# Optimization experiments

Hardware: AMD Instinct MI355X
Metric: run time of the kernel (lower is better)

The kernel has to match this reference:

```python
"""Hybrid chunk-causal streaming encoder trunk (4 layers).

Each layer: RMSNorm -> ONE combined input projection whose columns are split among
(a) a chunked gMLP spatial-gating mixer (4 head groups, 128-position blocks,
    block-causal at the 64-frame streaming-chunk granularity),
(b) an HGRN2 gated linear recurrence with state expansion (4 heads, 128x128 state,
    learned layer-wise forget lower bound, chunkwise form),
(c) two per-channel sigmoid merge gates (one per branch).
Each branch is projected to D_MODEL, gated, summed, then one output projection and a
residual add. Then RMSNorm -> gated ConvFFN (causal depthwise conv, width 3) ->
residual add. A final RMSNorm closes the trunk.

Input  x: (BATCH, SEQ, D_MODEL) float32
Output  : (BATCH, SEQ, D_MODEL)
"""
import jax, jax.numpy as jnp
from jax import lax

D_MODEL = 1024
BATCH = 2
SEQ = 8192
DEPTH = 4

CHUNK = 64
GM_BLOCK = 128
GM_HEADS = 4
GM_HEAD_DIM = 128
GM_DIM = GM_HEADS * GM_HEAD_DIM
HG_HEADS = 4
HG_DK = 128
HG_DV = 128
HG_FDIM = HG_HEADS * HG_DK
HG_IDIM = HG_HEADS * HG_DV
N_BRANCH = 2
D_FF = 2816
CONV_W = 3
EPS = 1e-6
TINY = 1e-30
LB_MAX = 0.999
IN_SIZES = (GM_DIM, GM_DIM, HG_FDIM, HG_FDIM, HG_IDIM, HG_IDIM, N_BRANCH * D_MODEL)
IN_COLS = 2 * GM_DIM + 2 * HG_FDIM + 2 * HG_IDIM + N_BRANCH * D_MODEL


def _split_cols(z, sizes):
    outs, start = [], 0
    for s in sizes:
        outs.append(z[..., start:start + s])
        start += s
    return outs


def _rmsnorm(x, g):
    xf = x.astype(jnp.float32)
    r = lax.rsqrt(jnp.mean(xf * xf, axis=-1, keepdims=True) + EPS)
    return (xf * r).astype(x.dtype) * g


def _layernorm(x, g, b):
    xf = x.astype(jnp.float32)
    mu = jnp.mean(xf, axis=-1, keepdims=True)
    var = jnp.mean(jnp.square(xf - mu), axis=-1, keepdims=True)
    return ((xf - mu) * lax.rsqrt(var + EPS)).astype(x.dtype) * g + b


def _gmlp_branch(u, v, ln_g, ln_b, ws, bs):
    B, S, _ = v.shape
    nb = S // GM_BLOCK
    v = _layernorm(v, ln_g, ln_b)
    vb = v.reshape(B, nb, GM_BLOCK, GM_HEADS, GM_HEAD_DIM)
    pos = jnp.arange(GM_BLOCK) // CHUNK
    mask = pos[:, None] >= pos[None, :]
    w = jnp.where(mask[None], ws, 0.0).astype(v.dtype)
    mixed = jnp.einsum('hij,bnjhd->bnihd', w, vb) + bs.T[None, None, :, :, None]
    return u * mixed.reshape(B, S, GM_DIM)


def _hgrn2_chunk_step(state, inp):
    q, k, g, v = inp
    C = q.shape[2]
    G = jnp.cumsum(g, axis=2)
    causal = jnp.tril(jnp.ones((C, C), dtype=bool))[None, None, :, :, None]
    diff = G[:, :, :, None, :] - G[:, :, None, :, :]
    decay = jnp.where(causal, jnp.exp(jnp.minimum(diff, 0.0)), 0.0)
    A = jnp.einsum('bhid,bhijd,bhjd->bhij', q, decay, k)
    o = jnp.einsum('bhij,bhje->bhie', A, v) + jnp.einsum('bhid,bhde->bhie', q * jnp.exp(G), state)
    G_last = G[:, :, -1:, :]
    state = jnp.exp(G_last[:, :, 0, :])[..., None] * state + \
        jnp.einsum('bhjd,bhje->bhde', k * jnp.exp(G_last - G), v)
    return state, o


def _hgrn2_branch(q, f, i, og, lb, norm_g):
    B, S, _ = q.shape
    nc = S // CHUNK
    out_dtype = i.dtype
    qf = jax.nn.silu(q.astype(jnp.float32))
    ff = f.astype(jnp.float32)
    lb = jnp.clip(lb.astype(jnp.float32), 0.0, LB_MAX)
    forget = lb + (1.0 - lb) * jax.nn.sigmoid(ff)
    g_log = jnp.log(jnp.maximum(forget, TINY))
    k = (1.0 - lb) * jax.nn.sigmoid(-ff)
    vf = i.astype(jnp.float32)

    def to_chunks(t, d):
        return t.reshape(B, nc, CHUNK, HG_HEADS, d).transpose(1, 0, 3, 2, 4)

    xs = (to_chunks(qf, HG_DK), to_chunks(k, HG_DK), to_chunks(g_log, HG_DK), to_chunks(vf, HG_DV))
    s0 = jnp.zeros((B, HG_HEADS, HG_DK, HG_DV), jnp.float32)
    _, o = lax.scan(_hgrn2_chunk_step, s0, xs)
    o = o.transpose(1, 0, 3, 2, 4).reshape(B, S, HG_HEADS, HG_DV).astype(out_dtype)
    o = _rmsnorm(o, norm_g) * jax.nn.silu(og.reshape(B, S, HG_HEADS, HG_DV))
    return o.reshape(B, S, HG_IDIM)


def _conv_ffn(h, w_up, conv_w, conv_b, w_down):
    S = h.shape[1]
    z = h @ w_up
    zp = jnp.pad(z, ((0, 0), (CONV_W - 1, 0), (0, 0)))
    zc = conv_b + sum(zp[:, t:t + S, :] * conv_w[t] for t in range(CONV_W))
    gate, val = zc[..., :D_FF], zc[..., D_FF:]
    return (jax.nn.silu(gate) * val) @ w_down


def setup_inputs(seed: int = 0) -> dict:
    key = jax.random.key(seed)
    ks = jax.random.split(key, 20)
    f32 = jnp.float32

    def nrm(k, shape, scale):
        return jax.random.normal(k, shape, f32) * scale

    return {
        "x": nrm(ks[0], (BATCH, SEQ, D_MODEL), 1.0),
        "mix_norm": 1.0 + nrm(ks[1], (DEPTH, D_MODEL), 0.05),
        "w_in": nrm(ks[2], (DEPTH, D_MODEL, IN_COLS), D_MODEL ** -0.5),
        "gm_ln_g": 1.0 + nrm(ks[3], (DEPTH, GM_DIM), 0.05),
        "gm_ln_b": nrm(ks[4], (DEPTH, GM_DIM), 0.02),
        "gm_ws": nrm(ks[5], (DEPTH, GM_HEADS, GM_BLOCK, GM_BLOCK), GM_BLOCK ** -0.5),
        "gm_bs": 1.0 + nrm(ks[6], (DEPTH, GM_HEADS, GM_BLOCK), 0.1),
        "hg_lb_logits": nrm(ks[7], (DEPTH, HG_FDIM), 0.5),
        "hg_norm_g": 1.0 + nrm(ks[8], (DEPTH, HG_DV), 0.05),
        "w_br_gm": nrm(ks[9], (DEPTH, GM_DIM, D_MODEL), GM_DIM ** -0.5),
        "w_br_hg": nrm(ks[10], (DEPTH, HG_IDIM, D_MODEL), HG_IDIM ** -0.5),
        "w_out": nrm(ks[11], (DEPTH, D_MODEL, D_MODEL), D_MODEL ** -0.5),
        "ffn_norm": 1.0 + nrm(ks[12], (DEPTH, D_MODEL), 0.05),
        "w_up": nrm(ks[13], (DEPTH, D_MODEL, 2 * D_FF), D_MODEL ** -0.5),
        "conv_w": nrm(ks[14], (DEPTH, CONV_W, 2 * D_FF), CONV_W ** -0.5),
        "conv_b": nrm(ks[15], (DEPTH, 2 * D_FF), 0.02),
        "w_down": nrm(ks[16], (DEPTH, D_FF, D_MODEL), D_FF ** -0.5),
        "final_norm": 1.0 + nrm(ks[17], (D_MODEL,), 0.05),
    }


def reference(x, mix_norm, w_in, gm_ln_g, gm_ln_b, gm_ws, gm_bs, hg_lb_logits, hg_norm_g,
              w_br_gm, w_br_hg, w_out, ffn_norm, w_up, conv_w, conv_b, w_down, final_norm):
    p = jax.nn.softmax(hg_lb_logits.astype(jnp.float32), axis=0)
    lower_bounds = jnp.cumsum(p, axis=0) - p[0:1]
    for l in range(DEPTH):
        h = _rmsnorm(x, mix_norm[l])
        z = h @ w_in[l]
        u, v, q, f, i, og, gates = _split_cols(z, IN_SIZES)
        a = _gmlp_branch(jax.nn.gelu(u, approximate=False), jax.nn.gelu(v, approximate=False),
                         gm_ln_g[l], gm_ln_b[l], gm_ws[l], gm_bs[l])
        b = _hgrn2_branch(q, f, i, og, lower_bounds[l], hg_norm_g[l])
        gate_a, gate_b = gates[..., :D_MODEL], gates[..., D_MODEL:]
        y = jax.nn.sigmoid(gate_a) * (a @ w_br_gm[l]) + jax.nn.sigmoid(gate_b) * (b @ w_br_hg[l])
        x = x + y @ w_out[l]
        h = _rmsnorm(x, ffn_norm[l])
        x = x + _conv_ffn(h, w_up[l], conv_w[l], conv_b[l], w_down[l])
    return _rmsnorm(x, final_norm)
```

## Files before the change

kernel.hip:

```cpp
#include <hip/hip_runtime.h>
#include <hip/hip_cooperative_groups.h>
#include <cstdio>
#include <cstdint>
namespace cg = cooperative_groups;
namespace pg8 {
#define PG8_LAS __attribute__((address_space(3)))
typedef unsigned short bf16_t;
typedef short bf16x8 __attribute__((ext_vector_type(8)));
typedef float f32x4 __attribute__((ext_vector_type(4)));
typedef unsigned u32x4 __attribute__((ext_vector_type(4)));
constexpr int BM = 256, BK = 64, HALF = 128, HTB = HALF * BK * 2  , STAGE_BYTES = 8 * HTB, NXCD = 8, WGM = 8;

__host__ __device__ __forceinline__ int lds_byte(int r, int c) { const int st = (r >> 4) * 2 + (c >> 5), rr = r & 15, cc = c & 31, ob = rr * 64 + cc * 2; return st * 1024 + (ob ^ (((ob >> 9) & 1) << 5)); }
__host__ __device__ __forceinline__ void stage_rc(int b, int& R, int& C) { const int st = b / 1024, sb = b % 1024, swz = sb ^ (((sb >> 9) & 1) << 5); R = (st >> 1) * 16 + swz / 64; C = (st & 1) * 32 + (swz % 64) / 2; }
__host__ __device__ __forceinline__ int perm32(int rho) { const int n = rho >> 4, i = rho & 15; return 8 * (i >> 2) + 4 * n + (i & 3); }

struct Unit { int pm, pn; };
struct Gemm { const bf16_t* A; const bf16_t* Bt; int M, N, K; };

struct StaticOrder {
    int nM, nN, nwg, G, c;
    __host__ __device__ void init(int M, int N, int G_, int c_) { nM = M / BM; nN = N / BM; nwg = nM * nN; G = G_; c = c_; }
    __host__ __device__ bool next(int i, Unit& u) const {
        const long L = (long)i * G + c; if (L >= nwg) return false;
// ... 204 lines not shown
    const f32x4* p = (const f32x4*)(ssq + (size_t)row * 16); const f32x4 s = (p[0] + p[1]) + (p[2] + p[3]);
    return rsqrtf(((s.x + s.y) + (s.z + s.w)) * (1.f / 1024.f) + EPS);
}

struct EpiIn {
    static constexpr bool PERM = true, AFTER_DRAIN = false;
    bf16_t *U, *V, *Q, *KK, *I, *OG, *GT; float* GL; const float* ssq; const float* lb;
    template <int SEG> __device__ __forceinline__ void body(const f32x4 (&acc)[2][2][4][2], const Unit& u, int wr, int wc, int fr, int fq) const {
        const int row0 = u.pm * 256 + wr * 64 + fr, pn = u.pn;
        bf16_t* base; int ldc, colt;
        if (SEG == 6) { base = GT; ldc = 2048; colt = (pn - 12) * 256; }
        else { ldc = 512; colt = (pn & 1) * 256; base = SEG == 0 ? U : SEG == 1 ? V : SEG == 2 ? Q : SEG == 3 ? KK : SEG == 4 ? I : OG; }
        const int col0 = colt + wc * 32 + 8 * fq;
#pragma unroll
        for (int ai = 0; ai < 2; ++ai)
#pragma unroll
            for (int m = 0; m < 4; ++m) {
                const int row = row0 + ai * 128 + m * 16; const float r = rowscale(ssq, row);
#pragma unroll
                for (int bj = 0; bj < 2; ++bj) {
                    const int c = col0 + bj * 128;
                    f32x4 v0 = acc[ai][bj][m][0] * r, v1 = acc[ai][bj][m][1] * r;
                    float o[8] = {v0[0], v0[1], v0[2], v0[3], v1[0], v1[1], v1[2], v1[3]};
                    if (SEG == 0 || SEG == 1) {
#pragma unroll
                        for (int e = 0; e < 8; e += 2) { f32x2 g = pg8::gelu_pk((f32x2){o[e], o[e + 1]}); o[e] = g.x; o[e + 1] = g.y; }
                    } else if (SEG == 2 || SEG == 5) {
#pragma unroll
                        for (int e = 0; e < 8; ++e) o[e] = silu(o[e]);
                    } else if (SEG == 6) {
#pragma unroll
                        for (int e = 0; e < 8; ++e) o[e] = sigm(o[e]);
                    } else if (SEG == 3) {
                        const f32x4 l0 = *(const f32x4*)(lb + c), l1 = *(const f32x4*)(lb + c + 4);
                        const float lbv[8] = {l0[0], l0[1], l0[2], l0[3], l1[0], l1[1], l1[2], l1[3]};
                        float g2[8];
#pragma unroll
                        for (int e = 0; e < 8; ++e) {
                            const float f = fminf(fmaxf(o[e], -80.f), 80.f);
                            const float ex = fexp2(-LOG2E * f), sg = frcp(1.f + ex);
                            const float fg = lbv[e] + (1.f - lbv[e]) * sg;
                            g2[e] = __builtin_amdgcn_logf(fmaxf(fg, 1e-30f));
                            o[e] = (1.f - lbv[e]) * (ex * sg);
                        }
                        float* gp = GL + (size_t)row * 512 + c;
                        *(f32x4*)gp = (f32x4){g2[0], g2[1], g2[2], g2[3]}; *(f32x4*)(gp + 4) = (f32x4){g2[4], g2[5], g2[6], g2[7]};
                    }
                    u32x4 w; w.x = pk2(o[0], o[1]); w.y = pk2(o[2], o[3]); w.z = pk2(o[4], o[5]); w.w = pk2(o[6], o[7]);
                    *(u32x4*)(base + (size_t)row * ldc + c) = w;
                }
                asm volatile("" ::: "memory");
            }
    }
    __device__ __forceinline__ void operator()(const f32x4 (&acc)[2][2][4][2], const Unit& u, int wr, int wc, int fr, int fq) const {
        const int seg = u.pn < 12 ? (u.pn >> 1) : 6;
        switch (seg) {
            case 0: body<0>(acc, u, wr, wc, fr, fq); break;
            case 1: body<1>(acc, u, wr, wc, fr, fq); break;
            case 2: body<2>(acc, u, wr, wc, fr, fq); break;
            case 3: body<3>(acc, u, wr, wc, fr, fq); break;
            case 4: body<4>(acc, u, wr, wc, fr, fq); break;
            case 5: body<5>(acc, u, wr, wc, fr, fq); break;
            default: body<6>(acc, u, wr, wc, fr, fq); break;
        }
    }
};
template <bool ADD> struct EpiBr {
    static constexpr bool PERM = true, AFTER_DRAIN = false;
    bf16_t* Y; const bf16_t* GT; int goff;
    __device__ __forceinline__ void operator()(const f32x4 (&acc)[2][2][4][2], const Unit& u, int wr, int wc, int fr, int fq) const {
        const int row0 = u.pm * 256 + wr * 64 + fr, col0 = u.pn * 256 + wc * 32 + 8 * fq;
#pragma unroll
        for (int ai = 0; ai < 2; ++ai)
#pragma unroll
            for (int m = 0; m < 4; ++m) {
                const int row = row0 + ai * 128 + m * 16;
#pragma unroll
                for (int bj = 0; bj < 2; ++bj) {
                    const int c = col0 + bj * 128;
                    float g[8]; unpack8(*(const u32x4*)(GT + (size_t)row * 2048 + goff + c), g);
                    const f32x4 v0 = acc[ai][bj][m][0], v1 = acc[ai][bj][m][1];
                    float o[8] = {v0[0] * g[0], v0[1] * g[1], v0[2] * g[2], v0[3] * g[3], v1[0] * g[4], v1[1] * g[5], v1[2] * g[6], v1[3] * g[7]};
                    bf16_t* yp = Y + (size_t)row * 1024 + c;
                    if (ADD) { float y[8]; unpack8(*(const u32x4*)yp, y);
#pragma unroll
                        for (int e = 0; e < 8; ++e) o[e] += y[e]; }
                    u32x4 w; w.x = pk2(o[0], o[1]); w.y = pk2(o[2], o[3]); w.z = pk2(o[4], o[5]); w.w = pk2(o[6], o[7]);
                    *(u32x4*)yp = w;
                }
                asm volatile("" ::: "memory");
            }
    }
};
struct EpiRes {
    static constexpr bool PERM = false, AFTER_DRAIN = false;
    float* x; bf16_t* xn; const float* g; float* ssq;
    __device__ __forceinline__ void operator()(const f32x4 (&acc)[2][2][4][2], const Unit& u, int wr, int wc, int fr, int fq) const {
        const int row0 = u.pm * 256 + wr * 64 + fr, col0 = u.pn * 256 + wc * 32 + 4 * fq;
#pragma unroll
        for (int ai = 0; ai < 2; ++ai)
#pragma unroll
            for (int m = 0; m < 4; ++m) {
                const int row = row0 + ai * 128 + m * 16; float ss = 0.f;
#pragma unroll
                for (int bj = 0; bj < 2; ++bj)
#pragma unroll
                    for (int n = 0; n < 2; ++n) {
                        const int c = col0 + bj * 128 + n * 16;
                        float* xp = x + (size_t)row * 1024 + c;
                        f32x4 xo = *(const f32x4*)xp; xo = xo + acc[ai][bj][m][n]; *(f32x4*)xp = xo;
                        ss += (xo[0] * xo[0] + xo[1] * xo[1]) + (xo[2] * xo[2] + xo[3] * xo[3]);
                        const f32x4 gv = *(const f32x4*)(g + c);
                        u32x2 w; w.x = pk2(xo[0] * gv[0], xo[1] * gv[1]); w.y = pk2(xo[2] * gv[2], xo[3] * gv[3]);
                        *(u32x2*)(xn + (size_t)row * 1024 + c) = w;
                    }
                ss += __shfl_xor(ss, 16); ss += __shfl_xor(ss, 32);
                if (fq == 0) ssq[(size_t)row * 16 + u.pn * 4 + wc] = ss;
                asm volatile("" ::: "memory");
            }
    }
};
struct EpiZ {
    static constexpr bool PERM = true, AFTER_DRAIN = false;
    bf16_t* Z; const float* ssq;
    __device__ __forceinline__ void operator()(const f32x4 (&acc)[2][2][4][2], const Unit& u, int wr, int wc, int fr, int fq) const {
        const int row0 = u.pm * 256 + wr * 64 + fr, col0 = u.pn * 256 + wc * 32 + 8 * fq;
#pragma unroll
        for (int ai = 0; ai < 2; ++ai)
#pragma unroll
            for (int m = 0; m < 4; ++m) {
                const int row = row0 + ai * 128 + m * 16; const float r = rowscale(ssq, row);
#pragma unroll
                for (int bj = 0; bj < 2; ++bj) {
                    const f32x4 v0 = acc[ai][bj][m][0] * r, v1 = acc[ai][bj][m][1] * r;
                    u32x4 w; w.x = pk2(v0[0], v0[1]); w.y = pk2(v0[2], v0[3]); w.z = pk2(v1[0], v1[1]); w.w = pk2(v1[2], v1[3]);
                    *(u32x4*)(Z + (size_t)row * NUP + col0 + bj * 128) = w;
                }
                asm volatile("" ::: "memory");
            }
    }
};

__device__ __forceinline__ void transpose_item(const float* W, int K, int N, bf16_t* WT, LAS float* scr, int item, int lane) {
    const int nblk = N / 32, kb = item / nblk, nb = item % nblk, k0 = 64 * kb, n0 = 32 * nb;
#pragma unroll 8
    for (int i = 0; i < 32; ++i) { const int kk = 2 * i + (lane >> 5); scr[kk * 33 + (lane & 31)] = W[(size_t)(k0 + kk) * N + n0 + (lane & 31)]; }
    asm volatile("s_waitcnt lgkmcnt(0)" ::: "memory");
    const int c = lane & 7;
#pragma unroll
    for (int j = 0; j < 4; ++j) { const int n = (lane >> 3) + 8 * j; const LAS float* s = scr + (8 * c) * 33 + n;
        u32x4 o; o.x = pk2(s[0 * 33], s[1 * 33]); o.y = pk2(s[2 * 33], s[3 * 33]); o.z = pk2(s[4 * 33], s[5 * 33]); o.w = pk2(s[6 * 33], s[7 * 33]);
        *(u32x4*)(WT + (size_t)(n0 + n) * K + k0 + 8 * c) = o; }
    asm volatile("s_waitcnt lgkmcnt(0)" ::: "memory");
}
__device__ __forceinline__ void convert_set(const Args& a, LAS unsigned char* lds, int set, int l) {
    const int tid = opaque_tid(), lane = tid & 63, wave = tid >> 6;
    LAS float* scr = (LAS float*)(lds + wave * 16384);
    const int gw = blockIdx.x * 8 + wave, NGW = gridDim.x * 8;
    unsigned char* ws = a.ws;
    if (set == 0) {
        constexpr int I0 = (D / 64) * (INC / 32), I1 = (512 / 64) * (D / 32), I3 = (D / 64) * (D / 32), NI = I0 + 2 * I1 + I3;
        for (int it = gw; it < NI; it += NGW) {
            int r = it;
            if (r < I0) { transpose_item(a.w_in + (size_t)l * D * INC, D, INC, (bf16_t*)(ws + WS_WIN), scr, r, lane); continue; } r -= I0;
            if (r < I1) { transpose_item(a.w_br_gm + (size_t)l * 512 * D, 512, D, (bf16_t*)(ws + WS_WGM), scr, r, lane); continue; } r -= I1;
            if (r < I1) { transpose_item(a.w_br_hg + (size_t)l * 512 * D, 512, D, (bf16_t*)(ws + WS_WHG), scr, r, lane); continue; } r -= I1;
            transpose_item(a.w_out + (size_t)l * D * D, D, D, (bf16_t*)(ws + WS_WOUT), scr, r, lane);
        }
    } else {
        constexpr int I0 = (D / 64) * (NUP / 32), I1 = (DFF / 64) * (D / 32), NI = I0 + I1;
        for (int it = gw; it < NI; it += NGW) {
            int r = it;
            if (r < I0) { transpose_item(a.w_up + (size_t)l * D * NUP, D, NUP, (bf16_t*)(ws + WS_WUP), scr, r, lane); continue; } r -= I0;
            transpose_item(a.w_down + (size_t)l * DFF * D, DFF, D, (bf16_t*)(ws + WS_WDN), scr, r, lane);
        }
    }
}

constexpr int LDQ = 136, LDV = 72, LDG = 132;
__device__ __forceinline__ bf16x8 ldfrag(const LAS bf16_t* base, int ld, int fr, int fq, int k0) { return *(const LAS bf16x8*)(base + fr * ld + k0 + fq * 8); }
#define MMA16(xf, yf, acc) __builtin_amdgcn_mfma_f32_16x16x32_bf16((xf), (yf), (acc), 0, 0, 0)

__device__ __forceinline__ void gmlp_unit(const Args& a, LAS unsigned char* lds, int unit, int l) {
    const int tid = opaque_tid(), lane = tid & 63, w = tid >> 6, fr = lane & 15, fq = lane >> 4;
    const int h = unit & 3, blk = (unit >> 2) & 63, b = unit >> 8;
    const size_t r0 = (size_t)b * SEQ + (size_t)blk * 128;
    LAS bf16_t* Vt = (LAS bf16_t*)lds;
    LAS bf16_t* Wl = Vt + 128 * LDQ;
    const bf16_t* Vg = (const bf16_t*)(a.ws + WS_V); bf16_t* Ug = (bf16_t*)(a.ws + WS_U);
    const float* lng = a.gm_ln_g + l * 512; const float* lnb = a.gm_ln_b + l * 512;
    for (int rr = 0; rr < 16; ++rr) {
        const int j = w * 16 + rr;
        float x[8]; unpack8(*(const u32x4*)(Vg + (r0 + j) * 512 + lane * 8), x);
        float s = ((x[0] + x[1]) + (x[2] + x[3])) + ((x[4] + x[5]) + (x[6] + x[7]));
        const float mean = wave_sum(s) * (1.f / 512.f);
        float q = 0.f;
#pragma unroll
        for (int e = 0; e < 8; ++e) { x[e] -= mean; q += x[e] * x[e]; }
        const float rstd = rsqrtf(wave_sum(q) * (1.f / 512.f) + EPS);
        if ((lane >> 4) == h) {
            const int d0 = (lane & 15) * 8, cg0 = h * 128 + d0;
#pragma unroll
            for (int e = 0; e < 8; ++e) Vt[(d0 + e) * LDQ + j] = (bf16_t)f2bf(x[e] * rstd * lng[cg0 + e] + lnb[cg0 + e]);
        }
    }
    const float* wsrc = a.gm_ws + (size_t)(l * 4 + h) * 16384;
#pragma unroll
    for (int it = 0; it < 8; ++it) {
        const int idx = it * 512 + tid, i = idx >> 5, j4 = (idx & 31) * 4;
        f32x4 wv = *(const f32x4*)(wsrc + i * 128 + j4);
        if ((i >> 6) < (j4 >> 6)) wv = (f32x4){0.f, 0.f, 0.f, 0.f};
        u32x2 o; o.x = pk2(wv[0], wv[1]); o.y = pk2(wv[2], wv[3]);
        *(LAS u32x2*)(Wl + i * LDQ + j4) = o;
    }
    __syncthreads();
    bf16x8 af[4];
#pragma unroll
    for (int ks = 0; ks < 4; ++ks) af[ks] = ldfrag(Wl + (w * 16) * LDQ, LDQ, fr, fq, ks * 32);
    const int i = w * 16 + fr; const float bias = a.gm_bs[(l * 4 + h) * 128 + i];
#pragma unroll
    for (int dt = 0; dt < 8; ++dt) {
        f32x4 acc = {0.f, 0.f, 0.f, 0.f};
#pragma unroll
        for (int ks = 0; ks < 4; ++ks) acc = MMA16(ldfrag(Vt + (dt * 16) * LDQ, LDQ, fr, fq, ks * 32), af[ks], acc);
        bf16_t* up = Ug + (r0 + i) * 512 + h * 128 + dt * 16 + 4 * fq;
        const u32x2 uu = *(const u32x2*)up;
        u32x2 o; o.x = pk2(bf2f(uu.x & 0xffffu) * (acc[0] + bias), bf2f(uu.x >> 16) * (acc[1] + bias));
        o.y = pk2(bf2f(uu.y & 0xffffu) * (acc[2] + bias), bf2f(uu.y >> 16) * (acc[3] + bias));
        *(u32x2*)up = o;
    }
    __syncthreads();
}

__device__ __forceinline__ void hg1_unit(const Args& a, LAS unsigned char* lds, int unit) {
    const int tid = opaque_tid(), lane = tid & 63, w = tid >> 6, fr = lane & 15, fq = lane >> 4;
    const int c = unit & 127, bh = unit >> 7, h = bh & 3, b = bh >> 2;
    const size_t r0 = (size_t)b * SEQ + (size_t)c * 64;
    LAS float* Gs = (LAS float*)lds;
    LAS float* Tot = Gs + 64 * LDG;
    LAS bf16_t* Vt = (LAS bf16_t*)(lds + 64 * LDG * 4 + 2048);
    LAS bf16_t* Kt = Vt + 128 * LDV;
    float* GLg = (float*)(a.ws + WS_GL); const bf16_t* Ig = (const bf16_t*)(a.ws + WS_I); const bf16_t* Kg = (const bf16_t*)(a.ws + WS_KK);
    const int d = tid & 127, sg = tid >> 7;
    float* gp = GLg + (r0 + sg * 16) * 512 + h * 128 + d;
    float g[16];
#pragma unroll
    for (int j = 0; j < 16; ++j) g[j] = gp[(size_t)j * 512];
#pragma unroll
    for (int j = 1; j < 16; ++j) g[j] += g[j - 1];
    Tot[sg * 128 + d] = g[15];
#pragma unroll
    for (int it = 0; it < 2; ++it) {
        const int idx = it * 512 + tid, j = idx >> 4, e0 = (idx & 15) * 8;
        const u32x4 raw = *(const u32x4*)(Ig + (r0 + j) * 512 + h * 128 + e0);
        const unsigned rw[4] = {raw.x, raw.y, raw.z, raw.w};
#pragma unroll
        for (int e = 0; e < 8; ++e) Vt[(e0 + e) * LDV + j] = (bf16_t)((rw[e >> 1] >> ((e & 1) * 16)) & 0xffffu);
    }
    __syncthreads();
    float off = 0.f;
#pragma unroll
    for (int s = 0; s < 3; ++s) off += (s < sg) ? Tot[s * 128 + d] : 0.f;
#pragma unroll
    for (int j = 0; j < 16; ++j) { g[j] += off; gp[(size_t)j * 512] = g[j]; Gs[(sg * 16 + j) * LDG + d] = g[j]; }
    __syncthreads();
#pragma unroll
    for (int it = 0; it < 2; ++it) {
        const int idx = it * 512 + tid, j = idx >> 4, d0 = (idx & 15) * 8;
        float kv[8]; unpack8(*(const u32x4*)(Kg + (r0 + j) * 512 + h * 128 + d0), kv);
#pragma unroll
        for (int e = 0; e < 8; ++e) Kt[(d0 + e) * LDV + j] = (bf16_t)f2bf(kv[e] * fexp2(Gs[63 * LDG + d0 + e] - Gs[j * LDG + d0 + e]));
    }
    if (tid < 128) ((float*)(a.ws + WS_DEC))[(size_t)unit * 128 + tid] = fexp2(Gs[63 * LDG + tid]);
    __syncthreads();
    bf16x8 af[2];
#pragma unroll
    for (int ks = 0; ks < 2; ++ks) af[ks] = ldfrag(Vt + (w * 16) * LDV, LDV, fr, fq, ks * 32);
    float* STg = (float*)(a.ws + WS_ST) + (size_t)unit * 16384;
#pragma unroll
    for (int dt = 0; dt < 8; ++dt) {
        f32x4 acc = {0.f, 0.f, 0.f, 0.f};
#pragma unroll
        for (int ks = 0; ks < 2; ++ks) acc = MMA16(ldfrag(Kt + (dt * 16) * LDV, LDV, fr, fq, ks * 32), af[ks], acc);
        *(f32x4*)(STg + (w * 16 + fr) * 128 + dt * 16 + 4 * fq) = acc;
    }
    __syncthreads();
}

__device__ __forceinline__ void hg_scan(const Args& a) {
    float* ST = (float*)(a.ws + WS_ST); const float* DEC = (const float*)(a.ws + WS_DEC);
    for (int idx = blockIdx.x * 512 + opaque_tid(); idx < 8 * 16384; idx += gridDim.x * 512) {
        const int bh = idx >> 14, ed = idx & 16383, d = ed & 127;
        float* p = ST + (size_t)bh * 128 * 16384 + ed; const float* dc = DEC + (size_t)bh * 128 * 128 + d;
        float S = 0.f;
#pragma unroll 8
        for (int c = 0; c < 128; ++c) { const float u = p[(size_t)c * 16384]; const float dec = dc[c * 128]; p[(size_t)c * 16384] = S; S = dec * S + u; }
    }
}

__device__ __forceinline__ void hg3_unit(const Args& a, LAS unsigned char* lds, int unit, int l) {
    const int tid = opaque_tid(), lane = tid & 63, w = tid >> 6, fr = lane & 15, fq = lane >> 4;
    const int c = unit & 127, bh = unit >> 7, h = bh & 3, b = bh >> 2;
    const size_t r0 = (size_t)b * SEQ + (size_t)c * 64;
    LAS float* Gs = (LAS float*)lds;
    LAS bf16_t* Qs = (LAS bf16_t*)(lds + 64 * LDG * 4);
    LAS bf16_t* Ks = Qs + 64 * LDQ;
    LAS bf16_t* Vt = Ks + 64 * LDQ;
    LAS bf16_t* As = Vt + 128 * LDV;
    LAS bf16_t* Sts = As + 64 * LDV;
    const float* GLg = (const float*)(a.ws + WS_GL); const bf16_t* Ig = (const bf16_t*)(a.ws + WS_I);
    const bf16_t* Qg = (const bf16_t*)(a.ws + WS_Q); const bf16_t* Kg = (const bf16_t*)(a.ws + WS_KK);
    const float* STg = (const float*)(a.ws + WS_ST) + (size_t)unit * 16384;
#pragma unroll
    for (int it = 0; it < 4; ++it) {
        const int idx = it * 512 + tid, j = idx >> 5, d4 = (idx & 31) * 4;
        *(LAS f32x4*)(Gs + j * LDG + d4) = *(const f32x4*)(GLg + (r0 + j) * 512 + h * 128 + d4);
    }
#pragma unroll
    for (int it = 0; it < 2; ++it) {
        const int idx = it * 512 + tid, j = idx >> 4, d0 = (idx & 15) * 8;
        *(LAS u32x4*)(Qs + j * LDQ + d0) = *(const u32x4*)(Qg + (r0 + j) * 512 + h * 128 + d0);
        *(LAS u32x4*)(Ks + j * LDQ + d0) = *(const u32x4*)(Kg + (r0 + j) * 512 + h * 128 + d0);
        const u32x4 raw = *(const u32x4*)(Ig + (r0 + j) * 512 + h * 128 + d0);
        const unsigned rw[4] = {raw.x, raw.y, raw.z, raw.w};
#pragma unroll
        for (int e = 0; e < 8; ++e) Vt[(d0 + e) * LDV + j] = (bf16_t)((rw[e >> 1] >> ((e & 1) * 16)) & 0xffffu);
    }
#pragma unroll
    for (int it = 0; it < 8; ++it) {
        const int idx = it * 512 + tid, e = idx >> 5, d4 = (idx & 31) * 4;
        const f32x4 s = *(const f32x4*)(STg + e * 128 + d4);
        u32x2 o; o.x = pk2(s[0], s[1]); o.y = pk2(s[2], s[3]);
        *(LAS u32x2*)(Sts + e * LDQ + d4) = o;
    }
    __syncthreads();
    {
        const int il = lane >> 4, jg = lane & 15;
#pragma unroll 1
        for (int gi = 0; gi < 2; ++gi) {
            const int g = gi ? 15 - w : w, i = 4 * g + il, nj = ((4 * g + 3) >> 4) + 1;
            float ac[4] = {0.f, 0.f, 0.f, 0.f};
#pragma unroll 2
            for (int d0 = 0; d0 < 128; d0 += 8) {
                float qv[8]; unpack8(*(const LAS u32x4*)(Qs + i * LDQ + d0), qv);
                const f32x4 gi0 = *(const LAS f32x4*)(Gs + i * LDG + d0), gi1 = *(const LAS f32x4*)(Gs + i * LDG + d0 + 4);
                const float giv[8] = {gi0[0], gi0[1], gi0[2], gi0[3], gi1[0], gi1[1], gi1[2], gi1[3]};
#pragma unroll
                for (int jj = 0; jj < 4; ++jj) {
                    if (jj < nj) {
                        const int j = jj * 16 + jg;
                        float kv[8]; unpack8(*(const LAS u32x4*)(Ks + j * LDQ + d0), kv);
                        const f32x4 gj0 = *(const LAS f32x4*)(Gs + j * LDG + d0), gj1 = *(const LAS f32x4*)(Gs + j * LDG + d0 + 4);
                        const float gjv[8] = {gj0[0], gj0[1], gj0[2], gj0[3], gj1[0], gj1[1], gj1[2], gj1[3]};
#pragma unroll
                        for (int e = 0; e < 8; ++e) ac[jj] += (qv[e] * kv[e]) * fexp2(fminf(giv[e] - gjv[e], 0.f));
                    }
                }
            }
#pragma unroll
            for (int jj = 0; jj < 4; ++jj) { const int j = jj * 16 + jg; As[i * LDV + j] = (bf16_t)f2bf((jj < nj && j <= i) ? ac[jj] : 0.f); }
        }
    }
    __syncthreads();
#pragma unroll
    for (int it = 0; it < 2; ++it) {
        const int idx = it * 512 + tid, j = idx >> 4, d0 = (idx & 15) * 8;
        float qv[8]; unpack8(*(const LAS u32x4*)(Qs + j * LDQ + d0), qv);
        const f32x4 g0 = *(const LAS f32x4*)(Gs + j * LDG + d0), g1 = *(const LAS f32x4*)(Gs + j * LDG + d0 + 4);
        u32x4 o; o.x = pk2(qv[0] * fexp2(g0[0]), qv[1] * fexp2(g0[1])); o.y = pk2(qv[2] * fexp2(g0[2]), qv[3] * fexp2(g0[3]));
        o.z = pk2(qv[4] * fexp2(g1[0]), qv[5] * fexp2(g1[1])); o.w = pk2(qv[6] * fexp2(g1[2]), qv[7] * fexp2(g1[3]));
        *(LAS u32x4*)(Qs + j * LDQ + d0) = o;
    }
    __syncthreads();
    {
        const int it = w & 3, eb = (w >> 2) * 4;
        bf16x8 af[2], qf[4];
#pragma unroll
        for (int ks = 0; ks < 2; ++ks) af[ks] = ldfrag(As + (it * 16) * LDV, LDV, fr, fq, ks * 32);
#pragma unroll
        for (int ks = 0; ks < 4; ++ks) qf[ks] = ldfrag(Qs + (it * 16) * LDQ, LDQ, fr, fq, ks * 32);
#pragma unroll
        for (int t = 0; t < 4; ++t) {
            const int et = eb + t; f32x4 acc = {0.f, 0.f, 0.f, 0.f};
#pragma unroll
            for (int ks = 0; ks < 2; ++ks) acc = MMA16(ldfrag(Vt + (et * 16) * LDV, LDV, fr, fq, ks * 32), af[ks], acc);
#pragma unroll
            for (int ks = 0; ks < 4; ++ks) acc = MMA16(ldfrag(Sts + (et * 16) * LDQ, LDQ, fr, fq, ks * 32), qf[ks], acc);
            *(LAS f32x4*)(Gs + (it * 16 + fr) * LDG + et * 16 + 4 * fq) = acc;
        }
    }
    __syncthreads();
    {
        bf16_t* OGg = (bf16_t*)(a.ws + WS_OG);
        const f32x2 ng = *(const f32x2*)(a.hg_norm_g + l * 128 + 2 * lane);
#pragma unroll
        for (int rr = 0; rr < 8; ++rr) {
            const int i = w * 8 + rr;
            const f32x2 o = *(const LAS f32x2*)(Gs + i * LDG + 2 * lane);
            const float r = rsqrtf(wave_sum(o.x * o.x + o.y * o.y) * (1.f / 128.f) + EPS);
            unsigned* op = (unsigned*)(OGg + (r0 + i) * 512 + h * 128 + 2 * lane);
            const unsigned og = *op;
            *op = pk2(o.x * r * ng.x * bf2f(og & 0xffffu), o.y * r * ng.y * bf2f(og >> 16));
        }
    }
    __syncthreads();
}

__device__ __forceinline__ void conv_act(const Args& a, int l) {
    const bf16_t* Z = (const bf16_t*)(a.ws + WS_Z); bf16_t* AC = (bf16_t*)(a.ws + WS_AC);
    const float* cw = a.conv_w + (size_t)l * 3 * NUP; const float* cb = a.conv_b + (size_t)l * NUP;
    constexpr int CCH = DFF / 8, NITEM = (M / 8) * CCH;
    for (int item = blockIdx.x * 512 + opaque_tid(); item < NITEM; item += gridDim.x * 512) {
        const int cc = item % CCH, rb = item / CCH, c = cc * 8, m0 = rb * 8, t0 = m0 & (SEQ - 1);
        float wg[3][8], wv[3][8], bg[8], bv[8];
#pragma unroll
        for (int t = 0; t < 3; ++t) {
            const f32x4 x0 = *(const f32x4*)(cw + t * NUP + c), x1 = *(const f32x4*)(cw + t * NUP + c + 4);
            const f32x4 y0 = *(const f32x4*)(cw + t * NUP + DFF + c), y1 = *(const f32x4*)(cw + t * NUP + DFF + c + 4);
#pragma unroll
            for (int e = 0; e < 4; ++e) { wg[t][e] = x0[e]; wg[t][4 + e] = x1[e]; wv[t][e] = y0[e]; wv[t][4 + e] = y1[e]; }
        }
        { const f32x4 x0 = *(const f32x4*)(cb + c), x1 = *(const f32x4*)(cb + c + 4), y0 = *(const f32x4*)(cb + DFF + c), y1 = *(const f32x4*)(cb + DFF + c + 4);
#pragma unroll
          for (int e = 0; e < 4; ++e) { bg[e] = x0[e]; bg[4 + e] = x1[e]; bv[e] = y0[e]; bv[4 + e] = y1[e]; } }
        float g2[8], g1[8], v2[8], v1[8];
        if (t0 == 0) {
#pragma unroll
            for (int e = 0; e < 8; ++e) { g2[e] = 0.f; g1[e] = 0.f; v2[e] = 0.f; v1[e] = 0.f; }
        } else {
            unpack8(*(const u32x4*)(Z + (size_t)(m0 - 2) * NUP + c), g2); unpack8(*(const u32x4*)(Z + (size_t)(m0 - 1) * NUP + c), g1);
            unpack8(*(const u32x4*)(Z + (size_t)(m0 - 2) * NUP + DFF + c), v2); unpack8(*(const u32x4*)(Z + (size_t)(m0 - 1) * NUP + DFF + c), v1);
        }
#pragma unroll
        for (int r = 0; r < 8; ++r) {
            float g0[8], v0[8];
            unpack8(*(const u32x4*)(Z + (size_t)(m0 + r) * NUP + c), g0); unpack8(*(const u32x4*)(Z + (size_t)(m0 + r) * NUP + DFF + c), v0);
            float o[8];
#pragma unroll
            for (int e = 0; e < 8; ++e) {
                const float zg = bg[e] + wg[0][e] * g2[e] + wg[1][e] * g1[e] + wg[2][e] * g0[e];
                const float zv = bv[e] + wv[0][e] * v2[e] + wv[1][e] * v1[e] + wv[2][e] * v0[e];
                o[e] = silu(zg) * zv;
                g2[e] = g1[e]; g1[e] = g0[e]; v2[e] = v1[e]; v1[e] = v0[e];
            }
            u32x4 w; w.x = pk2(o[0], o[1]); w.y = pk2(o[2], o[3]); w.z = pk2(o[4], o[5]); w.w = pk2(o[6], o[7]);
            *(u32x4*)(AC + (size_t)(m0 + r) * DFF + c) = w;
        }
    }
}

__device__ __forceinline__ void prologue(const Args& a, LAS unsigned char* lds) {
    const int tid = opaque_tid(), lane = tid & 63, wave = tid >> 6;
    if (blockIdx.x == 0) {
        float* LB = (float*)(a.ws + WS_LB);
        for (int c = tid; c < 512; c += 512) {
            const float x0 = a.hg_lb[c], x1 = a.hg_lb[512 + c], x2 = a.hg_lb[1024 + c], x3 = a.hg_lb[1536 + c];
            const float mx = fmaxf(fmaxf(x0, x1), fmaxf(x2, x3));
            const float e0 = __expf(x0 - mx), e1 = __expf(x1 - mx), e2 = __expf(x2 - mx), e3 = __expf(x3 - mx), inv = 1.f / (e0 + e1 + e2 + e3);
            const float p1 = e1 * inv, p2 = e2 * inv, p3 = e3 * inv;
            LB[c] = 0.f; LB[512 + c] = fminf(fmaxf(p1, 0.f), 0.999f); LB[1024 + c] = fminf(fmaxf(p1 + p2, 0.f), 0.999f); LB[1536 + c] = fminf(fmaxf(p1 + p2 + p3, 0.f), 0.999f);
        }
    }
    convert_set(a, lds, 0, 0);
    convert_set(a, lds, 1, 0);
    const int gw = blockIdx.x * 8 + wave, NGW = gridDim.x * 8;
    bf16_t* XN = (bf16_t*)(a.ws + WS_XN); float* ssq = (float*)(a.ws + WS_SSQ);
    for (int m = gw; m < M; m += NGW) {
        const f32x4* xr = (const f32x4*)(a.x + (size_t)m * D) + lane; f32x4* orow = (f32x4*)(a.out + (size_t)m * D) + lane;
        const f32x4* gr = (const f32x4*)a.mix_norm + lane; u32x2* xnr = (u32x2*)(XN + (size_t)m * D) + lane;
        float s = 0.f;
#pragma unroll
        for (int j = 0; j < 4; ++j) { const f32x4 v = xr[64 * j], g = gr[64 * j]; orow[64 * j] = v; s += (v.x * v.x + v.y * v.y) + (v.z * v.z + v.w * v.w);
            u32x2 o; o.x = pk2(v.x * g.x, v.y * g.y); o.y = pk2(v.z * g.z, v.w * g.w); xnr[64 * j] = o; }
        s = wave_sum(s);
        if (lane < 16) ssq[(size_t)m * 16 + lane] = lane == 0 ? s : 0.f;
    }
}
__device__ __forceinline__ void final_norm(const Args& a) {
    const int tid = opaque_tid(), lane = tid & 63, wave = tid >> 6;
    const int gw = blockIdx.x * 8 + wave, NGW = gridDim.x * 8;
    const float* ssq = (const float*)(a.ws + WS_SSQ);
    for (int m = gw; m < M; m += NGW) {
        const float r = rowscale(ssq, m);
        f32x4* orow = (f32x4*)(a.out + (size_t)m * D) + lane; const f32x4* gr = (const f32x4*)a.final_norm + lane;
#pragma unroll
        for (int j = 0; j < 4; ++j) { const f32x4 v = orow[64 * j], g = gr[64 * j]; orow[64 * j] = (f32x4){v.x * r * g.x, v.y * r * g.y, v.z * r * g.z, v.w * r * g.w}; }
    }
}

#define XB_TMO      128
#define XB_XCNT(j)  (256  + 64 * (j))
#define XB_XSUB(j)  (1280 + 64 * (j))
#define XB_XGEN(j)  (2304 + 64 * (j))
#define XB_TOP      3328
#define XB_TOPGEN   3392
#define XCD_BAR_WORDS 3456
#define XB_SPIN_CAP (1u << 18)

__device__ __forceinline__ unsigned xb_ld(unsigned* p)              { return __hip_atomic_load(p, __ATOMIC_RELAXED, __HIP_MEMORY_SCOPE_AGENT); }
__device__ __forceinline__ unsigned xb_add(unsigned* p, unsigned v) { return __hip_atomic_fetch_add(p, v, __ATOMIC_RELAXED, __HIP_MEMORY_SCOPE_AGENT); }
__device__ __forceinline__ unsigned xb_xcc_id() { return (unsigned)__builtin_amdgcn_s_getreg((3 << 11) | 20) & 0xFu; }
#define XB_SPIN(cond, bar) do { unsigned _sp = 0; while (cond) { __builtin_amdgcn_s_sleep(1); \
    if ((++_sp & 255u) == 0u) { if (xb_ld(&(bar)[XB_TMO])) break; if (_sp > XB_SPIN_CAP) { atomicAdd(&(bar)[XB_TMO], 1u); break; } } } } while (0)

struct XcdBarrier {
    unsigned* bar; unsigned x;
    volatile LAS unsigned* st;
};

__device__ __forceinline__ XcdBarrier xcd_barrier_post(unsigned* bar, volatile LAS unsigned* st) {
    XcdBarrier b; b.bar = bar; b.x = xb_xcc_id(); b.st = st;
    if (threadIdx.x == 0) (void)xb_add(&bar[XB_XCNT(b.x)], 1u);
    return b;
}
__device__ __forceinline__ void xcd_barrier_complete(unsigned* bar, unsigned x, unsigned& nloc, unsigned& nx) {
    const unsigned G = gridDim.x * gridDim.y * gridDim.z;
    unsigned sum, cnt, mine, sp = 0u;
    for (;;) {
        sum = 0u; cnt = 0u; mine = 0u;
#pragma unroll
        for (unsigned j = 0; j < 16; ++j) { const unsigned c = xb_ld(&bar[XB_XCNT(j)]); sum += c; cnt += (c > 0u) ? 1u : 0u; mine = (j == x) ? c : mine; }
        if (sum == G) break;
        __builtin_amdgcn_s_sleep(1);
        if ((++sp & 255u) == 0u) { if (xb_ld(&bar[XB_TMO])) break; if (sp > XB_SPIN_CAP) { atomicAdd(&bar[XB_TMO], 1u); break; } }
    }
    nloc = mine > 0u ? mine : 1u; nx = cnt > 0u ? cnt : 1u;
}

__device__ __forceinline__ void xcd_barrier(const XcdBarrier& b) {
    asm volatile("s_waitcnt vmcnt(0)" ::: "memory");
    __syncthreads();
    if (threadIdx.x == 0) {
        unsigned* bar = b.bar;
        __builtin_amdgcn_s_waitcnt(0);
        unsigned nloc = b.st[0], nx = b.st[1];
        if (nloc == 0u) { xcd_barrier_complete(bar, b.x, nloc, nx); b.st[0] = nloc; b.st[1] = nx; }
        const unsigned old = xb_add(&bar[XB_XSUB(b.x)], 1u);
        const unsigned gen = old / nloc;
        if (old + 1u == (gen + 1u) * nloc) {
            __builtin_amdgcn_fence(__ATOMIC_RELEASE, "agent");
            asm volatile("s_waitcnt vmcnt(0)" ::: "memory");
            const unsigned og = xb_add(&bar[XB_TOP], 1u);
            const unsigned tg = og / nx;
            if (og + 1u == (tg + 1u) * nx) xb_add(&bar[XB_TOPGEN], 1u);
            else XB_SPIN(xb_ld(&bar[XB_TOPGEN]) == tg, bar);
            __builtin_amdgcn_fence(__ATOMIC_ACQUIRE, "agent");
            xb_add(&bar[XB_XGEN(b.x)], 1u);
            asm volatile("s_waitcnt vmcnt(0)" ::: "memory");
        } else {
            XB_SPIN(xb_ld(&bar[XB_XGEN(b.x)]) == gen, bar);
            __builtin_amdgcn_fence(__ATOMIC_ACQUIRE, "agent");
            asm volatile("s_waitcnt vmcnt(0)" ::: "memory");
        }
    }
    __syncthreads();
}

__global__ void __launch_bounds__(512, 2) trunk_fwd(Args a) {
    extern __shared__ __attribute__((aligned(16))) unsigned char lds_raw[];
    LAS unsigned char* lds = (LAS unsigned char*)lds_raw;
    cg::grid_group grid = cg::this_grid();
    if (threadIdx.x < 64) ((LAS unsigned*)(lds + 131072 + 256))[threadIdx.x] = 0u;
    __syncthreads();
    XcdBarrier bar = xcd_barrier_post((unsigned*)a.ws + 4096, (volatile LAS unsigned*)(lds + 131072 + 256));
    unsigned char* ws = a.ws;
    const int G = gridDim.x, bx = blockIdx.x;
    bf16_t* XN; float* ssq;

#ifndef PH
#define PH 0xFFFF
#endif
    if (PH & 1) prologue(a, lds);
    grid.sync();
#define LAUNDER(p) asm volatile("" : "+s"(p))
#pragma unroll 1
    for (int l = 0; l < DEPTH; ++l) {
        if (PH & 2) { LAUNDER(ws); XN = (bf16_t*)(ws + WS_XN); ssq = (float*)(ws + WS_SSQ);
            pg8::Gemm g{XN, (const bf16_t*)(ws + WS_WIN), M, INC, D}; pg8::StaticOrder S; S.init(M, INC, G, bx);
            EpiIn E{(bf16_t*)(ws + WS_U), (bf16_t*)(ws + WS_V), (bf16_t*)(ws + WS_Q), (bf16_t*)(ws + WS_KK), (bf16_t*)(ws + WS_I), (bf16_t*)(ws + WS_OG), (bf16_t*)(ws + WS_GT),
                    (float*)(ws + WS_GL), ssq, (const float*)(ws + WS_LB) + l * 512};
            pg8::gemm_phase<EpiIn, pg8::StaticOrder, true, true>(lds, g, S, E);
        }
        xcd_barrier(bar);
        if (PH & 4) for (int u = bx; u < 1536; u += G) { if (u < 1024) hg1_unit(a, lds, u); else gmlp_unit(a, lds, u - 1024, l); }
        xcd_barrier(bar);
        if (PH & 8) { hg_scan(a);
        if (l > 0) convert_set(a, lds, 1, l); }
        xcd_barrier(bar);
        if (PH & 16) for (int u = bx; u < 1024; u += G) hg3_unit(a, lds, u, l);
        xcd_barrier(bar);
        if (PH & 32) { LAUNDER(ws);
            pg8::StaticOrder S; S.init(M, D, G, bx);
            pg8::Gemm g1{(const bf16_t*)(ws + WS_U), (const bf16_t*)(ws + WS_WGM), M, D, 512};
            EpiBr<false> E1{(bf16_t*)(ws + WS_Y), (const bf16_t*)(ws + WS_GT), 0};
            pg8::gemm_phase<EpiBr<false>, pg8::StaticOrder, true, true>(lds, g1, S, E1);
            pg8::Gemm g2{(const bf16_t*)(ws + WS_OG), (const bf16_t*)(ws + WS_WHG), M, D, 512};
            EpiBr<true> E2{(bf16_t*)(ws + WS_Y), (const bf16_t*)(ws + WS_GT), 1024};
            pg8::gemm_phase<EpiBr<true>, pg8::StaticOrder, true, true>(lds, g2, S, E2);
        }
        xcd_barrier(bar);
        if (PH & 64) { LAUNDER(ws); XN = (bf16_t*)(ws + WS_XN); ssq = (float*)(ws + WS_SSQ); float* xo = a.out; LAUNDER(xo);
            pg8::Gemm g{(const bf16_t*)(ws + WS_Y), (const bf16_t*)(ws + WS_WOUT), M, D, D}; pg8::StaticOrder S; S.init(M, D, G, bx);
            EpiRes E{xo, XN, a.ffn_norm + l * D, ssq};
            pg8::gemm_phase<EpiRes, pg8::StaticOrder, true, true>(lds, g, S, E);
        }
        xcd_barrier(bar);
        if (PH & 128) { LAUNDER(ws); XN = (bf16_t*)(ws + WS_XN); ssq = (float*)(ws + WS_SSQ);
            pg8::Gemm g{XN, (const bf16_t*)(ws + WS_WUP), M, NUP, D}; pg8::StaticOrder S; S.init(M, NUP, G, bx);
            EpiZ E{(bf16_t*)(ws + WS_Z), ssq};
            pg8::gemm_phase<EpiZ, pg8::StaticOrder, true, true>(lds, g, S, E);
        }
        xcd_barrier(bar);
        if (PH & 256) { conv_act(a, l);
        if (l + 1 < DEPTH) convert_set(a, lds, 0, l + 1); }
        xcd_barrier(bar);
        if (PH & 512) { LAUNDER(ws); XN = (bf16_t*)(ws + WS_XN); ssq = (float*)(ws + WS_SSQ); float* xo = a.out; LAUNDER(xo);
            pg8::Gemm g{(const bf16_t*)(ws + WS_AC), (const bf16_t*)(ws + WS_WDN), M, D, DFF}; pg8::StaticOrder S; S.init(M, D, G, bx);
            EpiRes E{xo, XN, l + 1 < DEPTH ? a.mix_norm + (l + 1) * D : a.final_norm, ssq};
            pg8::gemm_phase<EpiRes, pg8::StaticOrder, true, true>(lds, g, S, E);
        }
        xcd_barrier(bar);
    }
    if (PH & 1024) final_norm(a);
}

extern "C" void kernel_launch(void* const* d_in, const int* in_sizes, int n_in, void* d_out, int out_size, void* d_ws, size_t ws_size, hipStream_t stream) {
    static int grid = 0;
    if (grid == 0) {
        if (n_in != 18 || out_size != M * D || ws_size < WS_NEED) { fprintf(stderr, "kernel_launch: unexpected shapes (n_in %d, out %d, ws %zu < %zu)\n", n_in, out_size, ws_size, (size_t)WS_NEED); grid = -1; return; }
        int dev = 0, cus = 0, per_cu = 0;
        hipGetDevice(&dev); hipDeviceGetAttribute(&cus, hipDeviceAttributeMultiprocessorCount, dev);
        if (hipFuncSetAttribute((const void*)trunk_fwd, hipFuncAttributeMaxDynamicSharedMemorySize, LDS_BYTES) != hipSuccess) { fprintf(stderr, "kernel_launch: hipFuncSetAttribute failed\n"); grid = -1; return; }
        if (hipOccupancyMaxActiveBlocksPerMultiprocessor(&per_cu, (const void*)trunk_fwd, 512, LDS_BYTES) != hipSuccess || per_cu < 1) { fprintf(stderr, "kernel_launch: occupancy query says %d\n", per_cu); per_cu = 1; }
        (void)hipGetLastError();
        grid = cus * 1;
    }
    if (grid < 0) return;
    if (hipMemsetAsync(d_ws, 0, 65536, stream) != hipSuccess) { fprintf(stderr, "kernel_launch: memset failed\n"); return; }
    Args a{};
    const float** ap = (const float**)&a;
    for (int i = 0; i < 18; ++i) ap[i] = (const float*)d_in[i];
    a.out = (float*)d_out; a.ws = (unsigned char*)d_ws;
    void* args[] = {&a};
    hipError_t e = hipLaunchCooperativeKernel((const void*)trunk_fwd, dim3(grid), dim3(512), args, LDS_BYTES, stream);
    if (e != hipSuccess) fprintf(stderr, "cooperative launch failed: %s (grid %d)\n", hipGetErrorString(e), grid);
}
```

Baseline: 4.372 ms.

## Compute HGRN2 intra-chunk attention with MFMA using per-block rescaled keys and queries

The scalar FP32 intra-chunk decay-weighted Q·K loop in hg3_unit is replaced by 16x16 MFMA tiles. For each lower-triangular 16-row block, keys are pre-scaled by exp2 of the block's reference gate minus their own gate, and queries by their gate minus that reference. This factorises the decay so tensor cores can do the products. LDS is reorganised so the state and output buffers alias the scaled-key and query buffers, with an added barrier. Rescaling in bf16 with a clamp of 120 risks precision loss when decays are large. Default-off REP macros for repeating phases are also added for profiling.

```diff
diff --git a/kernel.hip b/kernel.hip
--- a/kernel.hip
+++ b/kernel.hip
@@ -530,74 +530,74 @@
     const int tid = opaque_tid(), lane = tid & 63, w = tid >> 6, fr = lane & 15, fq = lane >> 4;
     const int c = unit & 127, bh = unit >> 7, h = bh & 3, b = bh >> 2;
     const size_t r0 = (size_t)b * SEQ + (size_t)c * 64;
-    LAS float* Gs = (LAS float*)lds;
-    LAS bf16_t* Qs = (LAS bf16_t*)(lds + 64 * LDG * 4);
-    LAS bf16_t* Ks = Qs + 64 * LDQ;
-    LAS bf16_t* Vt = Ks + 64 * LDQ;
+    LAS bf16_t* Qh = (LAS bf16_t*)lds;
+    LAS bf16_t* Qt = Qh + 64 * LDQ;
+    LAS bf16_t* Kh = Qt + 64 * LDQ;
+    LAS bf16_t* Vt = Kh + 160 * LDQ;
     LAS bf16_t* As = Vt + 128 * LDV;
-    LAS bf16_t* Sts = As + 64 * LDV;
+    LAS bf16_t* Sts = Kh;
+    LAS float* Os = (LAS float*)Qh;
     const float* GLg = (const float*)(a.ws + WS_GL); const bf16_t* Ig = (const bf16_t*)(a.ws + WS_I);
     const bf16_t* Qg = (const bf16_t*)(a.ws + WS_Q); const bf16_t* Kg = (const bf16_t*)(a.ws + WS_KK);
     const float* STg = (const float*)(a.ws + WS_ST) + (size_t)unit * 16384;
 #pragma unroll
-    for (int it = 0; it < 4; ++it) {
-        const int idx = it * 512 + tid, j = idx >> 5, d4 = (idx & 31) * 4;
-        *(LAS f32x4*)(Gs + j * LDG + d4) = *(const f32x4*)(GLg + (r0 + j) * 512 + h * 128 + d4);
-    }
-#pragma unroll
     for (int it = 0; it < 2; ++it) {
         const int idx = it * 512 + tid, j = idx >> 4, d0 = (idx & 15) * 8;
-        *(LAS u32x4*)(Qs + j * LDQ + d0) = *(const u32x4*)(Qg + (r0 + j) * 512 + h * 128 + d0);
-        *(LAS u32x4*)(Ks + j * LDQ + d0) = *(const u32x4*)(Kg + (r0 + j) * 512 + h * 128 + d0);
-        const u32x4 raw = *(const u32x4*)(Ig + (r0 + j) * 512 + h * 128 + d0);
+        const int J = __builtin_amdgcn_readfirstlane(j >> 4);
+        const size_t go = (r0 + j) * 512 + h * 128 + d0;
+        float qv[8], kv[8]; unpack8(*(const u32x4*)(Qg + go), qv); unpack8(*(const u32x4*)(Kg + go), kv);
+        const f32x4 ga = *(const f32x4*)(GLg + go), gb = *(const f32x4*)(GLg + go + 4);
+        const float gj[8] = {ga[0], ga[1], ga[2], ga[3], gb[0], gb[1], gb[2], gb[3]};
+        const u32x4 raw = *(const u32x4*)(Ig + go);
+        {
+            u32x4 o; o.x = pk2(qv[0] * fexp2(gj[0]), qv[1] * fexp2(gj[1])); o.y = pk2(qv[2] * fexp2(gj[2]), qv[3] * fexp2(gj[3]));
+            o.z = pk2(qv[4] * fexp2(gj[4]), qv[5] * fexp2(gj[5])); o.w = pk2(qv[6] * fexp2(gj[6]), qv[7] * fexp2(gj[7]));
+            *(LAS u32x4*)(Qt + j * LDQ + d0) = o;
+        }
+#pragma unroll
+        for (int I = 0; I < 4; ++I) {
+            if (I >= J) {
+                const size_t ro = (r0 + 16 * I) * 512 + h * 128 + d0;
+                const f32x4 ra = *(const f32x4*)(GLg + ro), rb = *(const f32x4*)(GLg + ro + 4);
+                const float rf[8] = {ra[0], ra[1], ra[2], ra[3], rb[0], rb[1], rb[2], rb[3]};
+                float kh[8];
+#pragma unroll
+                for (int e = 0; e < 8; ++e) kh[e] = kv[e] * fexp2(fminf(rf[e] - gj[e], 120.f));
+                u32x4 o; o.x = pk2(kh[0], kh[1]); o.y = pk2(kh[2], kh[3]); o.z = pk2(kh[4], kh[5]); o.w = pk2(kh[6], kh[7]);
+                *(LAS u32x4*)(Kh + (8 * I * (I + 1) + j) * LDQ + d0) = o;
+                if (I == J) {
+                    u32x4 q; q.x = pk2(qv[0] * fexp2(gj[0] - rf[0]), qv[1] * fexp2(gj[1] - rf[1])); q.y = pk2(qv[2] * fexp2(gj[2] - rf[2]), qv[3] * fexp2(gj[3] - rf[3]));
+                    q.z = pk2(qv[4] * fexp2(gj[4] - rf[4]), qv[5] * fexp2(gj[5] - rf[5])); q.w = pk2(qv[6] * fexp2(gj[6] - rf[6]), qv[7] * fexp2(gj[7] - rf[7]));
+                    *(LAS u32x4*)(Qh + j * LDQ + d0) = q;
+                }
+            }
+        }
         const unsigned rw[4] = {raw.x, raw.y, raw.z, raw.w};
 #pragma unroll
         for (int e = 0; e < 8; ++e) Vt[(d0 + e) * LDV + j] = (bf16_t)((rw[e >> 1] >> ((e & 1) * 16)) & 0xffffu);
     }
+    for (int idx = tid; idx < 64 * LDV / 8; idx += 512) *(LAS u32x4*)(As + idx * 8) = (u32x4){0u, 0u, 0u, 0u};
+    __syncthreads();
+#pragma unroll 1
+    for (int t = w; t < 10; t += 8) {
+        const int I = t >= 6 ? 3 : t >= 3 ? 2 : t >= 1 ? 1 : 0, J = t - (I * (I + 1)) / 2;
+        f32x4 acc = {0.f, 0.f, 0.f, 0.f};
+#pragma unroll
+        for (int ks = 0; ks < 4; ++ks) acc = MMA16(ldfrag(Kh + (8 * I * (I + 1) + 16 * J) * LDQ, LDQ, fr, fq, ks * 32), ldfrag(Qh + (16 * I) * LDQ, LDQ, fr, fq, ks * 32), acc);
+        if (I == J) {
+#pragma unroll
+            for (int r = 0; r < 4; ++r) acc[r] = (4 * fq + r <= fr) ? acc[r] : 0.f;
+        }
+        u32x2 o; o.x = pk2(acc[0], acc[1]); o.y = pk2(acc[2], acc[3]);
+        *(LAS u32x2*)(As + (16 * I + fr) * LDV + 16 * J + 4 * fq) = o;
+    }
+    __syncthreads();
 #pragma unroll
     for (int it = 0; it < 8; ++it) {
         const int idx = it * 512 + tid, e = idx >> 5, d4 = (idx & 31) * 4;
-        const f32x4 s = *(const f32x4*)(STg + e * 128 + d4);
-        u32x2 o; o.x = pk2(s[0], s[1]); o.y = pk2(s[2], s[3]);
+        const f32x4 sv = *(const f32x4*)(STg + e * 128 + d4);
+        u32x2 o; o.x = pk2(sv[0], sv[1]); o.y = pk2(sv[2], sv[3]);
         *(LAS u32x2*)(Sts + e * LDQ + d4) = o;
-    }
-    __syncthreads();
-    {
-        const int il = lane >> 4, jg = lane & 15;
-#pragma unroll 1
-        for (int gi = 0; gi < 2; ++gi) {
-            const int g = gi ? 15 - w : w, i = 4 * g + il, nj = ((4 * g + 3) >> 4) + 1;
-            float ac[4] = {0.f, 0.f, 0.f, 0.f};
-#pragma unroll 2
-            for (int d0 = 0; d0 < 128; d0 += 8) {
-                float qv[8]; unpack8(*(const LAS u32x4*)(Qs + i * LDQ + d0), qv);
-                const f32x4 gi0 = *(const LAS f32x4*)(Gs + i * LDG + d0), gi1 = *(const LAS f32x4*)(Gs + i * LDG + d0 + 4);
-                const float giv[8] = {gi0[0], gi0[1], gi0[2], gi0[3], gi1[0], gi1[1], gi1[2], gi1[3]};
-#pragma unroll
-                for (int jj = 0; jj < 4; ++jj) {
-                    if (jj < nj) {
-                        const int j = jj * 16 + jg;
-                        float kv[8]; unpack8(*(const LAS u32x4*)(Ks + j * LDQ + d0), kv);
-                        const f32x4 gj0 = *(const LAS f32x4*)(Gs + j * LDG + d0), gj1 = *(const LAS f32x4*)(Gs + j * LDG + d0 + 4);
-                        const float gjv[8] = {gj0[0], gj0[1], gj0[2], gj0[3], gj1[0], gj1[1], gj1[2], gj1[3]};
-#pragma unroll
-                        for (int e = 0; e < 8; ++e) ac[jj] += (qv[e] * kv[e]) * fexp2(fminf(giv[e] - gjv[e], 0.f));
-                    }
-                }
-            }
-#pragma unroll
-            for (int jj = 0; jj < 4; ++jj) { const int j = jj * 16 + jg; As[i * LDV + j] = (bf16_t)f2bf((jj < nj && j <= i) ? ac[jj] : 0.f); }
-        }
-    }
-    __syncthreads();
-#pragma unroll
-    for (int it = 0; it < 2; ++it) {
-        const int idx = it * 512 + tid, j = idx >> 4, d0 = (idx & 15) * 8;
-        float qv[8]; unpack8(*(const LAS u32x4*)(Qs + j * LDQ + d0), qv);
-        const f32x4 g0 = *(const LAS f32x4*)(Gs + j * LDG + d0), g1 = *(const LAS f32x4*)(Gs + j * LDG + d0 + 4);
-        u32x4 o; o.x = pk2(qv[0] * fexp2(g0[0]), qv[1] * fexp2(g0[1])); o.y = pk2(qv[2] * fexp2(g0[2]), qv[3] * fexp2(g0[3]));
-        o.z = pk2(qv[4] * fexp2(g1[0]), qv[5] * fexp2(g1[1])); o.w = pk2(qv[6] * fexp2(g1[2]), qv[7] * fexp2(g1[3]));
-        *(LAS u32x4*)(Qs + j * LDQ + d0) = o;
     }
     __syncthreads();
     {
@@ -606,7 +606,8 @@
 #pragma unroll
         for (int ks = 0; ks < 2; ++ks) af[ks] = ldfrag(As + (it * 16) * LDV, LDV, fr, fq, ks * 32);
 #pragma unroll
-        for (int ks = 0; ks < 4; ++ks) qf[ks] = ldfrag(Qs + (it * 16) * LDQ, LDQ, fr, fq, ks * 32);
+        for (int ks = 0; ks < 4; ++ks) qf[ks] = ldfrag(Qt + (it * 16) * LDQ, LDQ, fr, fq, ks * 32);
+        __syncthreads();
 #pragma unroll
         for (int t = 0; t < 4; ++t) {
             const int et = eb + t; f32x4 acc = {0.f, 0.f, 0.f, 0.f};
@@ -614,7 +615,7 @@
             for (int ks = 0; ks < 2; ++ks) acc = MMA16(ldfrag(Vt + (et * 16) * LDV, LDV, fr, fq, ks * 32), af[ks], acc);
 #pragma unroll
             for (int ks = 0; ks < 4; ++ks) acc = MMA16(ldfrag(Sts + (et * 16) * LDQ, LDQ, fr, fq, ks * 32), qf[ks], acc);
-            *(LAS f32x4*)(Gs + (it * 16 + fr) * LDG + et * 16 + 4 * fq) = acc;
+            *(LAS f32x4*)(Os + (it * 16 + fr) * LDG + et * 16 + 4 * fq) = acc;
         }
     }
     __syncthreads();
@@ -624,7 +625,7 @@
 #pragma unroll
         for (int rr = 0; rr < 8; ++rr) {
             const int i = w * 8 + rr;
-            const f32x2 o = *(const LAS f32x2*)(Gs + i * LDG + 2 * lane);
+            const f32x2 o = *(const LAS f32x2*)(Os + i * LDG + 2 * lane);
             const float r = rsqrtf(wave_sum(o.x * o.x + o.y * o.y) * (1.f / 128.f) + EPS);
             unsigned* op = (unsigned*)(OGg + (r0 + i) * 512 + h * 128 + 2 * lane);
             const unsigned og = *op;
@@ -803,6 +804,14 @@
 #define LAUNDER(p) asm volatile("" : "+s"(p))
 #pragma unroll 1
     for (int l = 0; l < DEPTH; ++l) {
+#ifndef REP_P1
+#define REP_P1 1
+#endif
+#ifndef REP_P5
+#define REP_P5 1
+#endif
+#pragma unroll 1
+        for (int rep = 0; rep < REP_P1; ++rep)
         if (PH & 2) { LAUNDER(ws); XN = (bf16_t*)(ws + WS_XN); ssq = (float*)(ws + WS_SSQ);
             pg8::Gemm g{XN, (const bf16_t*)(ws + WS_WIN), M, INC, D}; pg8::StaticOrder S; S.init(M, INC, G, bx);
             EpiIn E{(bf16_t*)(ws + WS_U), (bf16_t*)(ws + WS_V), (bf16_t*)(ws + WS_Q), (bf16_t*)(ws + WS_KK), (bf16_t*)(ws + WS_I), (bf16_t*)(ws + WS_OG), (bf16_t*)(ws + WS_GT),
@@ -833,6 +842,8 @@
             pg8::gemm_phase<EpiRes, pg8::StaticOrder, true, true>(lds, g, S, E);
         }
         xcd_barrier(bar);
+#pragma unroll 1
+        for (int rep = 0; rep < REP_P5; ++rep)
         if (PH & 128) { LAUNDER(ws); XN = (bf16_t*)(ws + WS_XN); ssq = (float*)(ws + WS_SSQ);
             pg8::Gemm g{XN, (const bf16_t*)(ws + WS_WUP), M, NUP, D}; pg8::StaticOrder S; S.init(M, NUP, G, bx);
             EpiZ E{(bf16_t*)(ws + WS_Z), ssq};
```

Measured after the change: 4.031 ms. 1.08x faster.
